# Optimization experiments

Measured on AMD Instinct MI355X. Metric: run time of the kernel, lower is better.

Reference implementation:

```python
"""Two layers of a hybrid diffusion / flow-matching trunk with parallel head groups, run for a context pass and for a denoising step that share the same weights.

Each layer has three pre-RMSNorm sub-layers, all adaLN-modulated (shift, scale, gate from SiLU(cond) @ w_mod + b_mod):
  1) half-step SwiGLU FFN (residual weight 1/2),
  2) token mixing with parallel head groups: one combined input projection whose columns are split among
     A) differential attention (4 heads, two 64-d q/k maps per head, 128-d values, learned lambda, per-head RMSNorm),
     B) short gated convolution (256 channels, y = B * conv3(C * h), centred depthwise width-3),
     C) chunked spatial-gating MLP (4 groups x 64 channels, u * (W_s v + b), 128x128 position mixing per group, bidirectional),
     outputs concatenated into one output projection,
  3) half-step SwiGLU FFN (residual weight 1/2).
A final RMSNorm closes the trunk.

Context tokens (no position) are modulated by c_ctx and read only context tokens. Latent tokens (grid of width GRID_W,
2-D axial rotary on attention q/k) are modulated by c; their attention queries use ONE softmax per map over
[cached context keys ; latent keys]; convolution and chunk-MLP see the latent sequence alone.

Inputs:
  x_prompt (BATCH, SEQ, D_MODEL)              context tokens of group (i)
  x_sample (DEC_BATCH, DEC_SEQ, D_MODEL)      noisy latent tokens of group (ii)
  cache_k  (DEC_BATCH, DEPTH, ATTN_HEADS, PAST_LEN, 2*ATTN_DH)  cached context keys [k1|k2] per layer
  cache_v  (DEC_BATCH, DEPTH, ATTN_HEADS, PAST_LEN, 2*ATTN_DH)  cached context values per layer
  c        (DEC_BATCH, D_MODEL)               conditioning vectors of the denoising requests
  c_ctx    (D_MODEL,)                         learned conditioning vector for context tokens
  weights stacked over DEPTH.
Outputs (tuple): (y_prompt (BATCH, SEQ, D_MODEL), y_sample (DEC_BATCH, DEC_SEQ, D_MODEL),
  new_k (BATCH, DEPTH, ATTN_HEADS, SEQ, 2*ATTN_DH), new_v (BATCH, DEPTH, ATTN_HEADS, SEQ, 2*ATTN_DH))
"""
import math
import jax, jax.numpy as jnp
from jax import lax

D_MODEL = 1024
BATCH = 16
SEQ = 256
DEPTH = 2
DEC_BATCH = 8
DEC_SEQ = 1024
PAST_LEN = 256

GRID_W = 64
MIX_WIDTH = D_MODEL
ATTN_HEADS = 4
ATTN_DH = 64
ATTN_WIDTH = ATTN_HEADS * 2 * ATTN_DH
CONV_CH = MIX_WIDTH // 4
CHUNK = 128
CHUNK_GROUPS = 4
CHUNK_CH = MIX_WIDTH // 4
CHUNK_GDIM = CHUNK_CH // CHUNK_GROUPS
D_FF = 2816
N_MOD = 9
Q_BLOCK = 128
ROPE_BASE = 10000.0
ROPE_FREQS = ATTN_DH // 4
QKV_W = ATTN_HEADS * 2 * ATTN_DH
IN_SPLITS = (QKV_W, 2 * QKV_W, 3 * QKV_W,
             3 * QKV_W + CONV_CH, 3 * QKV_W + 2 * CONV_CH, 3 * QKV_W + 3 * CONV_CH,
             3 * QKV_W + 3 * CONV_CH + CHUNK_CH)
IN_WIDTH = 3 * QKV_W + 3 * CONV_CH + 2 * CHUNK_CH


def rms_norm(x, g, eps=1e-6):
    xf = x.astype(jnp.float32)
    y = xf * lax.rsqrt(jnp.mean(xf * xf, axis=-1, keepdims=True) + eps)
    return (y * g.astype(jnp.float32)).astype(x.dtype)


def swiglu(h, w_gu, w_d):
    g, u = jnp.split(h @ w_gu, 2, axis=-1)
    return (jax.nn.silu(g) * u) @ w_d


def axial_rope_tables(n_tokens):
    n_rows = n_tokens // GRID_W
    row = jnp.repeat(jnp.arange(n_rows, dtype=jnp.float32), GRID_W)
    col = jnp.tile(jnp.arange(GRID_W, dtype=jnp.float32), n_rows)
    inv = ROPE_BASE ** (-jnp.arange(ROPE_FREQS, dtype=jnp.float32) / ROPE_FREQS)
    ang = jnp.concatenate([row[:, None] * inv, col[:, None] * inv], axis=-1)
    return jnp.cos(ang), jnp.sin(ang)


def apply_rope(x, cos, sin):
    cos = cos[:, None, :].astype(x.dtype)
    sin = sin[:, None, :].astype(x.dtype)
    x1, x2 = jnp.split(x, 2, axis=-1)
    return jnp.concatenate([x1 * cos - x2 * sin, x2 * cos + x1 * sin], axis=-1)


def diff_attention(q, k, v, lam):
    B, H, Sq = q.shape[:3]
    nb = Sq // Q_BLOCK
    qb = q.reshape(B, H, nb, Q_BLOCK, 2, ATTN_DH).transpose(2, 0, 1, 3, 4, 5)
    scale = ATTN_DH ** -0.5

    def one_block(q_blk):
        s = jnp.einsum('bhqmd,bhkmd->bhmqk', q_blk, k).astype(jnp.float32) * scale
        p = jax.nn.softmax(s, axis=-1)
        a = p[:, :, 0] - lam * p[:, :, 1]
        return jnp.einsum('bhqk,bhkd->bhqd', a.astype(v.dtype), v)

    o = lax.map(one_block, qb)
    return o.transpose(1, 2, 0, 3, 4).reshape(B, H, Sq, 2 * ATTN_DH)


def token_mixers(h, p, layer_idx, rope, ctx_kv):
    B, S, _ = h.shape
    z = h @ p['w_in']
    q, k, v, gb, gc, hc, u, vc = jnp.split(z, IN_SPLITS, axis=-1)

    q = q.reshape(B, S, ATTN_HEADS, 2, ATTN_DH).transpose(0, 2, 1, 3, 4)
    k = k.reshape(B, S, ATTN_HEADS, 2, ATTN_DH).transpose(0, 2, 1, 3, 4)
    v = v.reshape(B, S, ATTN_HEADS, 2 * ATTN_DH).transpose(0, 2, 1, 3)
    if rope is None:
        keys, vals = k, v
        new_kv = (k.reshape(B, ATTN_HEADS, S, 2 * ATTN_DH), v)
    else:
        cos, sin = rope
        q = apply_rope(q, cos, sin)
        k = apply_rope(k, cos, sin)
        ck, cv = ctx_kv
        P = ck.shape[2]
        keys = jnp.concatenate([ck.reshape(B, ATTN_HEADS, P, 2, ATTN_DH).astype(k.dtype), k], axis=2)
        vals = jnp.concatenate([cv.astype(v.dtype), v], axis=2)
        new_kv = None
    lam_p = p['attn_lam'].astype(jnp.float32)
    lam_init = 0.8 - 0.6 * math.exp(-0.3 * layer_idx)
    lam = jnp.exp(jnp.sum(lam_p[0] * lam_p[1])) - jnp.exp(jnp.sum(lam_p[2] * lam_p[3])) + lam_init
    o = diff_attention(q, keys, vals, lam)
    o = rms_norm(o, p['attn_subln_g'][:, None, :]) * (1.0 - lam_init)
    y_attn = o.transpose(0, 2, 1, 3).reshape(B, S, ATTN_WIDTH)

    xc = gc * hc
    xp = jnp.pad(xc, ((0, 0), (1, 1), (0, 0)))
    w = p['conv_w']
    y_conv = gb * (w[0] * xp[:, :-2] + w[1] * xp[:, 1:-1] + w[2] * xp[:, 2:])

    nck = S // CHUNK
    vr = vc.reshape(B, nck, CHUNK, CHUNK_GROUPS, CHUNK_GDIM)
    sp = jnp.einsum('gpq,bnqgc->bnpgc', p['chunk_ws'], vr) + p['chunk_b'].T[None, None, :, :, None]
    y_chunk = u * sp.reshape(B, S, CHUNK_CH)

    y = jnp.concatenate([y_attn, y_conv, y_chunk], axis=-1) @ p['w_out']
    return y, new_kv


def trunk_layer(x, cond, p, layer_idx, rope, ctx_kv):
    m = jax.nn.silu(cond) @ p['w_mod'] + p['b_mod']
    sh1, sc1, g1, sh2, sc2, g2, sh3, sc3, g3 = jnp.split(m[:, None, :], N_MOD, axis=-1)
    h = rms_norm(x, p['norm_g'][0]) * (1.0 + sc1) + sh1
    x = x + 0.5 * g1 * swiglu(h, p['ffn1_w_gu'], p['ffn1_w_d'])
    h = rms_norm(x, p['norm_g'][1]) * (1.0 + sc2) + sh2
    y, new_kv = token_mixers(h, p, layer_idx, rope, ctx_kv)
    x = x + g2 * y
    h = rms_norm(x, p['norm_g'][2]) * (1.0 + sc3) + sh3
    x = x + 0.5 * g3 * swiglu(h, p['ffn2_w_gu'], p['ffn2_w_d'])
    return x, new_kv


def setup_inputs(seed: int = 0) -> dict:
    key = jax.random.key(seed)
    ks = jax.random.split(key, 24)
    f32 = jnp.float32

    def nrm(k, shape, scale):
        return jax.random.normal(k, shape, f32) * scale

    D, F = D_MODEL, D_FF
    return {
        "x_prompt": nrm(ks[0], (BATCH, SEQ, D), 1.0),
        "x_sample": nrm(ks[1], (DEC_BATCH, DEC_SEQ, D), 1.0),
        "cache_k": nrm(ks[2], (DEC_BATCH, DEPTH, ATTN_HEADS, PAST_LEN, 2 * ATTN_DH), 1.0),
        "cache_v": nrm(ks[3], (DEC_BATCH, DEPTH, ATTN_HEADS, PAST_LEN, 2 * ATTN_DH), 1.0),
        "c": nrm(ks[4], (DEC_BATCH, D), 1.0),
        "c_ctx": nrm(ks[5], (D,), 1.0),
        "w_mod": nrm(ks[6], (DEPTH, D, N_MOD * D), 0.5 * D ** -0.5),
        "b_mod": nrm(ks[7], (DEPTH, N_MOD * D), 0.02),
        "norm_g": 1.0 + nrm(ks[8], (DEPTH, 3, D), 0.02),
        "ffn1_w_gu": nrm(ks[9], (DEPTH, D, 2 * F), D ** -0.5),
        "ffn1_w_d": nrm(ks[10], (DEPTH, F, D), F ** -0.5),
        "ffn2_w_gu": nrm(ks[11], (DEPTH, D, 2 * F), D ** -0.5),
        "ffn2_w_d": nrm(ks[12], (DEPTH, F, D), F ** -0.5),
        "w_in": nrm(ks[13], (DEPTH, D, IN_WIDTH), D ** -0.5),
        "w_out": nrm(ks[14], (DEPTH, MIX_WIDTH, D), MIX_WIDTH ** -0.5),
        "attn_lam": nrm(ks[15], (DEPTH, 4, ATTN_DH), 0.1),
        "attn_subln_g": 1.0 + nrm(ks[16], (DEPTH, ATTN_HEADS, 2 * ATTN_DH), 0.02),
        "conv_w": nrm(ks[17], (DEPTH, 3, CONV_CH), 3 ** -0.5),
        "chunk_ws": nrm(ks[18], (DEPTH, CHUNK_GROUPS, CHUNK, CHUNK), CHUNK ** -0.5),
        "chunk_b": 1.0 + nrm(ks[19], (DEPTH, CHUNK_GROUPS, CHUNK), 0.1),
        "final_norm_g": 1.0 + nrm(ks[20], (D,), 0.02),
    }


def reference(x_prompt, x_sample, cache_k, cache_v, c, c_ctx, w_mod, b_mod, norm_g,
              ffn1_w_gu, ffn1_w_d, ffn2_w_gu, ffn2_w_d, w_in, w_out, attn_lam,
              attn_subln_g, conv_w, chunk_ws, chunk_b, final_norm_g):
    def layer_params(l):
        return dict(w_mod=w_mod[l], b_mod=b_mod[l], norm_g=norm_g[l],
                    ffn1_w_gu=ffn1_w_gu[l], ffn1_w_d=ffn1_w_d[l],
                    ffn2_w_gu=ffn2_w_gu[l], ffn2_w_d=ffn2_w_d[l],
                    w_in=w_in[l], w_out=w_out[l], attn_lam=attn_lam[l],
                    attn_subln_g=attn_subln_g[l], conv_w=conv_w[l],
                    chunk_ws=chunk_ws[l], chunk_b=chunk_b[l])

    xp = x_prompt
    ks_list, vs_list = [], []
    cond_ctx = c_ctx[None, :]
    for l in range(DEPTH):
        xp, (k_l, v_l) = trunk_layer(xp, cond_ctx, layer_params(l), l, None, None)
        ks_list.append(k_l)
        vs_list.append(v_l)
    y_prompt = rms_norm(xp, final_norm_g)
    new_k = jnp.stack(ks_list, axis=1)
    new_v = jnp.stack(vs_list, axis=1)

    xs = x_sample
    rope = axial_rope_tables(xs.shape[1])
    for l in range(DEPTH):
        xs, _ = trunk_layer(xs, c, layer_params(l), l, rope, (cache_k[:, l], cache_v[:, l]))
    y_sample = rms_norm(xs, final_norm_g)

    return (y_prompt, y_sample, new_k, new_v)
```

## Files before the change

### kernel.hip

```cpp
#include <hip/hip_runtime.h>
#include <hip/hip_cooperative_groups.h>
#include <cstdio>
#include <cstdint>
namespace cg = cooperative_groups;
namespace pg8 {
#define PG8_LAS __attribute__((address_space(3)))
typedef unsigned short bf16_t;
typedef short bf16x8 __attribute__((ext_vector_type(8)));
typedef float f32x4 __attribute__((ext_vector_type(4)));
typedef unsigned u32x4 __attribute__((ext_vector_type(4)));
constexpr int BM = 256, BK = 64, HALF = 128, HTB = HALF * BK * 2  , STAGE_BYTES = 8 * HTB, NXCD = 8, WGM = 8;

__host__ __device__ __forceinline__ int lds_byte(int r, int c) { const int st = (r >> 4) * 2 + (c >> 5), rr = r & 15, cc = c & 31, ob = rr * 64 + cc * 2; return st * 1024 + (ob ^ (((ob >> 9) & 1) << 5)); }
__host__ __device__ __forceinline__ void stage_rc(int b, int& R, int& C) { const int st = b / 1024, sb = b % 1024, swz = sb ^ (((sb >> 9) & 1) << 5); R = (st >> 1) * 16 + swz / 64; C = (st & 1) * 32 + (swz % 64) / 2; }
__host__ __device__ __forceinline__ int perm32(int rho) { const int n = rho >> 4, i = rho & 15; return 8 * (i >> 2) + 4 * n + (i & 3); }

struct Unit { int pm, pn; };
struct Gemm { const bf16_t* A; const bf16_t* Bt; int M, N, K; };

struct StaticOrder {
    int nM, nN, nwg, G, c;
    __host__ __device__ void init(int M, int N, int G_, int c_) { nM = M / BM; nN = N / BM; nwg = nM * nN; G = G_; c = c_; }
    __host__ __device__ void initmn(int nM_, int nN_, int G_, int c_) { nM = nM_; nN = nN_; nwg = nM * nN; G = G_; c = c_; }
    __host__ __device__ bool next(int i, Unit& u) const {
        const long L = (long)i * G + c; if (L >= nwg) return false;
        int wgid = (int)L; { const int q = nwg / NXCD, r = nwg % NXCD, xcd = wgid % NXCD, off = wgid / NXCD; wgid = (xcd < r ? xcd * (q + 1) : r * (q + 1) + (xcd - r) * q) + off; }
        const int nig = WGM * nN, gid = wgid / nig, fm = gid * WGM, gsz = (nM - fm) < WGM ? (nM - fm) : WGM;
        u.pm = fm + ((wgid % nig) % gsz); u.pn = (wgid % nig) / gsz; return true;
    }
    __device__ __forceinline__ void a_ready(const Unit&) const {}
    __device__ __forceinline__ void done(const Unit&) const {}
};

__device__ __forceinline__ unsigned cvt_pk_bf16(float lo, float hi) { unsigned r; asm volatile("v_cvt_pk_bf16_f32 %0, %1, %2" : "=v"(r) : "v"(lo), "v"(hi)); return r; }
typedef float f32x2 __attribute__((ext_vector_type(2)));
template <class Epi, class Sched, bool ALIGN_EPI = false, bool SP2 = false, int MB = 4>
__device__ __forceinline__ void gemm_phase(PG8_LAS unsigned char* lds, const Gemm g, const Sched& S, const Epi& E, int tid) {
    asm volatile("" : "+v"(tid));
    const int wid = __builtin_amdgcn_readfirstlane(tid >> 6), lane = tid & 63, wr = wid >> 2, wc = wid & 3, fr = lane & 15, fq = lane >> 4;
    const int K = g.K, nt = K / BK;
    const bool lightw = SP2 && MB == 3 && wid >= 6;
    unsigned voffA[2], voffB[2];
#pragma unroll
    for (int i = 0; i < 2; ++i) { int R, C; stage_rc(tid * 16 + i * 8192, R, C); const int Rb = Epi::PERM ? ((R & ~31) + perm32(R & 31)) : R;
        const int Ra = MB == 4 ? R : R - 16 * (R >> 6);
        voffA[i] = (unsigned)(Ra * K + C) * 2u; voffB[i] = (unsigned)(Rb * K + C) * 2u; }
    const size_t kstep = (size_t)(BK * 2);
    const size_t hstep = (size_t)HALF * K * 2;
    const size_t tstep = 2 * hstep;
    const size_t hstepA = (size_t)(32 * MB) * K * 2, tstepA = 2 * hstepA;
    const unsigned ldsw = (unsigned)wid * 1024u;
    const int aoff = lds_byte(wr * 64 + fr, fq * 8), boff = lds_byte(wc * 32 + fr, fq * 8);
#define PG8_SA(b, h) (((b) * 2 + (h)) * HTB)
#define PG8_SB(b, h) ((4 + (b) * 2 + (h)) * HTB)
#define PG8_STAGE(bufoff, gbase, voff) do { _Pragma("unroll") for (int _i = 0; _i < 2; ++_i) \
        __builtin_amdgcn_global_load_lds((const unsigned*)((const char*)(gbase) + (voff)[_i]), (PG8_LAS unsigned*)(lds + (bufoff) + ldsw + _i * 8192), 16, 0, 0); } while (0)
#define PG8_LDA(dst, b, h) do { _Pragma("unroll") for (int m = 0; m < MB; ++m) _Pragma("unroll") for (int k = 0; k < 2; ++k) dst[m][k] = *(const PG8_LAS bf16x8*)(lds + PG8_SA(b, h) + aoff + m * 2048 + k * 1024); } while (0)
#define PG8_LDB(dst, b, h) do { _Pragma("unroll") for (int n = 0; n < 2; ++n) _Pragma("unroll") for (int k = 0; k < 2; ++k) dst[n][k] = *(const PG8_LAS bf16x8*)(lds + PG8_SB(b, h) + boff + n * 2048 + k * 1024); } while (0)
#define PG8_MMA(ai, bj, At, Bt) do { __builtin_amdgcn_s_setprio(1); _Pragma("unroll") for (int m = 0; m < MB; ++m) _Pragma("unroll") for (int n = 0; n < 2; ++n) _Pragma("unroll") for (int k = 0; k < 2; ++k) \
        acc[ai][bj][m][n] = __builtin_amdgcn_mfma_f32_16x16x32_bf16(Bt[n][k], At[m][k], acc[ai][bj][m][n], 0, 0, 0); __builtin_amdgcn_s_setprio(0); } while (0)
#define PG8_WAIT_V(n) asm volatile("s_waitcnt vmcnt(" #n ")" ::: "memory")
#define PG8_STAGE_A(bufoff, gbase, voff) do { if (!lightw) PG8_STAGE(bufoff, gbase, voff); } while (0)
#define PG8_WAIT_VL(n, nl) do { if (lightw) asm volatile("s_waitcnt vmcnt(" #nl ")" ::: "memory"); else asm volatile("s_waitcnt vmcnt(" #n ")" ::: "memory"); } while (0)
#define PG8_WAIT_L(n) asm volatile("s_waitcnt lgkmcnt(" #n ")" ::: "memory")
#define PG8_BAR __builtin_amdgcn_s_barrier()
#define PG8_SCHED __builtin_amdgcn_sched_barrier(0)
    Unit cur, nxt; int ui = 0;
    if (!S.next(0, cur)) return;
    PG8_LAS float* tabs = (PG8_LAS float*)(lds + STAGE_BYTES + 1024);
    if constexpr (Epi::HAS_TAB) { typename Epi::Pre p0_ = E.pre_load(cur, tid); E.pre_store(p0_, tabs, tid); }
    f32x4 acc[2][2][4][2];
#pragma unroll
    for (int a = 0; a < 2; ++a)
#pragma unroll
        for (int b = 0; b < 2; ++b)
#pragma unroll
            for (int m = 0; m < 4; ++m)
#pragma unroll
                for (int n = 0; n < 2; ++n) acc[a][b][m][n] = (f32x4){0.f, 0.f, 0.f, 0.f};
    bf16x8 At[4][2], B0[2][2], B1[2][2];
    const char* cA = (const char*)g.A + (size_t)cur.pm * tstepA; const char* cB = (const char*)g.Bt + (size_t)cur.pn * tstep;
    S.a_ready(cur);
    if constexpr (SP2) {
        PG8_STAGE(PG8_SB(0, 0), cB, voffB); PG8_STAGE(PG8_SB(0, 1), cB + hstep, voffB); PG8_STAGE_A(PG8_SA(0, 0), cA, voffA); PG8_STAGE_A(PG8_SA(0, 1), cA + hstepA, voffA);
        if (wr == 1) PG8_BAR;
        PG8_WAIT_VL(2, 0); PG8_BAR;
        PG8_STAGE(PG8_SB(1, 0), cB + kstep, voffB); PG8_STAGE_A(PG8_SA(1, 0), cA + kstep, voffA); PG8_STAGE(PG8_SB(1, 1), cB + hstep + kstep, voffB);
        PG8_WAIT_VL(6, 4); PG8_BAR;
    } else {
        PG8_STAGE(PG8_SB(0, 0), cB, voffB); PG8_STAGE(PG8_SA(0, 0), cA, voffA); PG8_STAGE(PG8_SB(0, 1), cB + hstep, voffB); PG8_STAGE(PG8_SA(0, 1), cA + hstepA, voffA);
        if (wr == 1) PG8_BAR;
        PG8_WAIT_V(4); PG8_BAR;
        PG8_STAGE(PG8_SB(1, 0), cB + kstep, voffB); PG8_STAGE(PG8_SA(1, 0), cA + kstep, voffA); PG8_STAGE(PG8_SB(1, 1), cB + hstep + kstep, voffB);
        PG8_WAIT_V(6); PG8_BAR;
    }
    for (;;) {
        const bool has_next = S.next(ui + 1, nxt);
        const char* nA = has_next ? (const char*)g.A + (size_t)nxt.pm * tstepA : cA; const char* nB = has_next ? (const char*)g.Bt + (size_t)nxt.pn * tstep : cB;
        for (int t = 0; t < nt; t += 2) {
            const bool last = (t == nt - 2);
            const char* a1 = cA + (size_t)(t + 1) * kstep;
            const char* a2 = last ? nA : cA + (size_t)(t + 2) * kstep; const char* b2 = last ? nB : cB + (size_t)(t + 2) * kstep;
            const char* a3 = a2 + kstep; const char* b3 = b2 + kstep;
            if (last && has_next) S.a_ready(nxt);
            if constexpr (SP2) {
            PG8_LDB(B0, 0, 0); PG8_LDB(B1, 0, 1); PG8_SCHED; PG8_LDA(At, 0, 0); PG8_STAGE_A(PG8_SA(1, 1), a1 + hstepA, voffA);
            PG8_WAIT_VL(8, 4); PG8_WAIT_L(0); PG8_BAR; PG8_MMA(0, 0, At, B0); PG8_MMA(0, 1, At, B1); PG8_BAR; PG8_SCHED;
            PG8_LDA(At, 0, 1); PG8_STAGE(PG8_SB(0, 0), b2, voffB); PG8_STAGE(PG8_SB(0, 1), b2 + hstep, voffB); PG8_STAGE_A(PG8_SA(0, 0), a2, voffA);
            PG8_WAIT_VL(8, 4); PG8_WAIT_L(0); PG8_BAR; PG8_MMA(1, 0, At, B0); PG8_MMA(1, 1, At, B1); PG8_BAR; PG8_SCHED;
            PG8_LDB(B0, 1, 0); PG8_LDB(B1, 1, 1); PG8_SCHED; PG8_LDA(At, 1, 0); PG8_STAGE_A(PG8_SA(0, 1), a2 + hstepA, voffA);
            PG8_WAIT_VL(8, 4); PG8_WAIT_L(0); PG8_BAR; PG8_MMA(0, 0, At, B0); PG8_MMA(0, 1, At, B1); PG8_BAR; PG8_SCHED;
            PG8_LDA(At, 1, 1); PG8_STAGE(PG8_SB(1, 0), b3, voffB); PG8_STAGE(PG8_SB(1, 1), b3 + hstep, voffB); PG8_STAGE_A(PG8_SA(1, 0), a3, voffA);
            PG8_WAIT_VL(8, 4); PG8_WAIT_L(0); PG8_BAR; PG8_MMA(1, 0, At, B0); PG8_MMA(1, 1, At, B1); PG8_BAR; PG8_SCHED;
            } else {
            PG8_LDB(B0, 0, 0); PG8_SCHED; PG8_LDA(At, 0, 0); PG8_STAGE(PG8_SA(1, 1), a1 + hstepA, voffA);
            PG8_WAIT_L(8); PG8_BAR; PG8_WAIT_L(0); PG8_MMA(0, 0, At, B0); PG8_BAR; PG8_SCHED;
            PG8_LDB(B1, 0, 1); PG8_STAGE(PG8_SB(0, 0), b2, voffB);
            PG8_BAR; PG8_WAIT_L(0); PG8_MMA(0, 1, At, B1); PG8_BAR;
            PG8_LDA(At, 0, 1); PG8_STAGE(PG8_SA(0, 0), a2, voffA);
            PG8_BAR; PG8_WAIT_L(0); PG8_MMA(1, 0, At, B0); PG8_BAR; PG8_SCHED;
            PG8_STAGE(PG8_SB(0, 1), b2 + hstep, voffB);
            PG8_WAIT_V(6); PG8_BAR; PG8_MMA(1, 1, At, B1); PG8_BAR;
            PG8_LDB(B0, 1, 0); PG8_SCHED; PG8_LDA(At, 1, 0); PG8_STAGE(PG8_SA(0, 1), a2 + hstepA, voffA);
            PG8_WAIT_L(8); PG8_BAR; PG8_WAIT_L(0); PG8_MMA(0, 0, At, B0); PG8_BAR; PG8_SCHED;
            PG8_LDB(B1, 1, 1); PG8_STAGE(PG8_SB(1, 0), b3, voffB);
            PG8_BAR; PG8_WAIT_L(0); PG8_MMA(0, 1, At, B1); PG8_BAR;
            PG8_LDA(At, 1, 1); PG8_STAGE(PG8_SA(1, 0), a3, voffA);
            PG8_BAR; PG8_WAIT_L(0); PG8_MMA(1, 0, At, B0); PG8_BAR; PG8_SCHED;
            PG8_STAGE(PG8_SB(1, 1), b3 + hstep, voffB);
            PG8_WAIT_V(6); PG8_BAR; PG8_MMA(1, 1, At, B1); PG8_BAR;
            }
        }
        if constexpr (ALIGN_EPI) { if (wr == 0) PG8_BAR; }
        if constexpr (Epi::HAS_TAB) {
            typename Epi::Pre pn_; if (has_next) pn_ = E.pre_load(nxt, tid);
            E(acc, cur, wr, wc, fr, fq, tabs + (ui & 1) * Epi::TABSZ);
            if (has_next) E.pre_store(pn_, tabs + ((ui + 1) & 1) * Epi::TABSZ, tid);
            S.done(cur);
        } else
        if constexpr (!Epi::AFTER_DRAIN) { E(acc, cur, wr, wc, fr, fq); S.done(cur); }
        if (!has_next) break;
#pragma unroll
        for (int a = 0; a < 2; ++a)
#pragma unroll
            for (int b = 0; b < 2; ++b)
#pragma unroll
                for (int m = 0; m < 4; ++m)
#pragma unroll
                    for (int n = 0; n < 2; ++n) acc[a][b][m][n] = (f32x4){0.f, 0.f, 0.f, 0.f};
        cur = nxt; cA = nA; cB = nB; ++ui;
        if constexpr (ALIGN_EPI) { if (wr == 1) PG8_BAR; }
    }
    PG8_WAIT_V(0);
    if constexpr (!ALIGN_EPI) { if (wr == 0) PG8_BAR; }
    PG8_BAR;
    if constexpr (Epi::AFTER_DRAIN) { E.fused(acc, cur, wr, wc, fr, fq, lds, wid, lane); S.done(cur); }
#undef PG8_SA
#undef PG8_SB
#undef PG8_STAGE
#undef PG8_LDA
#undef PG8_LDB
#undef PG8_MMA
#undef PG8_WAIT_V
#undef PG8_WAIT_VL
#undef PG8_STAGE_A
#undef PG8_WAIT_L
#undef PG8_BAR
#undef PG8_SCHED
}
}

constexpr int D = 1024, FF = 2816, NGU = 5632, NIN = 2816;
constexpr int M_CTX = 4096, M = 12288;
constexpr int NMOD = 9216;
constexpr size_t MiB = 1u << 20;
constexpr size_t WS_MOD = 1 * MiB, WS_ROPE = 1 * MiB + 768 * 1024, WS_W = 2 * MiB;
constexpr size_t W_GU1 = 0, W_D1 = 11534336, W_IN = 17301504, W_OUT = 23068672, W_GU2 = 25165824, W_D2 = 36700160, W_LAYER = 42467328;
constexpr size_t WS_X = WS_W + 2 * W_LAYER;
constexpr size_t WS_H = WS_X + (size_t)M * D * 4;
constexpr size_t WS_Y = WS_H + (size_t)M * D * 2;
constexpr size_t WS_ACT = WS_Y + (size_t)M * D * 2;
constexpr size_t WS_END = WS_ACT + (size_t)M * FF * 2;
constexpr size_t WS_BIAS = WS_END;
constexpr int NBIAS = NGU + NIN + NGU, BOFF_GU1 = 0, BOFF_IN = NGU, BOFF_GU2 = NGU + NIN;
constexpr size_t WS_PSS = WS_BIAS + (size_t)2 * 9 * NBIAS * 4;
constexpr size_t WS_END2 = WS_PSS + (size_t)M * 16 * 4;
constexpr int LDS_BYTES = 147456;
constexpr int NTHREADS = 512;

#define LAS __attribute__((address_space(3)))
typedef unsigned short bf16;
typedef unsigned v4u __attribute__((ext_vector_type(4)));
typedef unsigned v2u __attribute__((ext_vector_type(2)));
typedef float f32x4 __attribute__((ext_vector_type(4)));
typedef short bf16x8 __attribute__((ext_vector_type(8)));
typedef short s16x4 __attribute__((ext_vector_type(4)));

struct Args { const float* in[21]; float* out; unsigned char* ws; };
typedef const __attribute__((address_space(4))) Args* KArgs;
__device__ __forceinline__ int lane_id_fresh() { int l; asm volatile("v_mbcnt_lo_u32_b32 %0, -1, 0\n\tv_mbcnt_hi_u32_b32 %0, -1, %0" : "=v"(l)); return l; }
__device__ __forceinline__ KArgs kargs() { KArgs p = (KArgs)__builtin_amdgcn_kernarg_segment_ptr(); asm volatile("" : "+s"(p)); return p; }

__device__ __forceinline__ unsigned pk2(float lo, float hi) { return pg8::cvt_pk_bf16(lo, hi); }
__device__ __forceinline__ v4u pack8(f32x4 a, f32x4 b) { v4u w; w.x = pk2(a[0], a[1]); w.y = pk2(a[2], a[3]); w.z = pk2(b[0], b[1]); w.w = pk2(b[2], b[3]); return w; }
__device__ __forceinline__ float bflo(unsigned u) { return __uint_as_float(u << 16); }
__device__ __forceinline__ float bfhi(unsigned u) { return __uint_as_float(u & 0xffff0000u); }
__device__ __forceinline__ float wave_sum(float v) {
#pragma unroll
    for (int o = 1; o < 64; o <<= 1) v += __shfl_xor(v, o);
    return v;
}
__device__ __forceinline__ float xmax16_32(float v) {
    auto a = __builtin_amdgcn_permlane16_swap(__float_as_uint(v), __float_as_uint(v), false, false); v = fmaxf(__uint_as_float(a[0]), __uint_as_float(a[1]));
    auto b = __builtin_amdgcn_permlane32_swap(__float_as_uint(v), __float_as_uint(v), false, false); return fmaxf(__uint_as_float(b[0]), __uint_as_float(b[1]));
}
__device__ __forceinline__ float xsum16_32(float v) {
    auto a = __builtin_amdgcn_permlane16_swap(__float_as_uint(v), __float_as_uint(v), false, false); v = __uint_as_float(a[0]) + __uint_as_float(a[1]);
    auto b = __builtin_amdgcn_permlane32_swap(__float_as_uint(v), __float_as_uint(v), false, false); return __uint_as_float(b[0]) + __uint_as_float(b[1]);
}
__device__ __forceinline__ float silu_f(float x) { return x * __builtin_amdgcn_rcpf(1.f + __builtin_amdgcn_exp2f(-1.4426950408889634f * x)); }

__device__ __forceinline__ void load_rstd(const float* PSS, int row0, int fq, float (&rstd)[2][4]) {
#pragma unroll
    for (int ai = 0; ai < 2; ++ai)
#pragma unroll
        for (int m = 0; m < 4; ++m) {
            const f32x4 t = *((const f32x4*)(PSS + (unsigned)(row0 + ai * 128 + m * 16) * 16) + fq);
            rstd[ai][m] = (t[0] + t[1]) + (t[2] + t[3]);
        }
#pragma unroll
    for (int ai = 0; ai < 2; ++ai)
#pragma unroll
        for (int m = 0; m < 4; ++m) {
            float q = rstd[ai][m]; q += __shfl_xor(q, 16); q += __shfl_xor(q, 32);
            rstd[ai][m] = 1.f / sqrtf(q * (1.f / D) + 1e-6f);
        }
}
struct TabPre { f32x4 a, b, c, d; };
__device__ __forceinline__ TabPre tab_pre_load(const unsigned char* ws, int bias_off, const pg8::Unit& u, int tid) {
    TabPre p;
    if (tid < 256) { const f32x4* pp = (const f32x4*)((const float*)(ws + WS_PSS) + (unsigned)(u.pm * 256 + tid) * 16); p.a = pp[0]; p.b = pp[1]; p.c = pp[2]; p.d = pp[3]; }
    else { const int cond = u.pm < 16 ? 0 : 1 + ((u.pm - 16) >> 2);
        p.a[0] = ((const float*)(ws + WS_BIAS))[(unsigned)(bias_off + cond * NBIAS + u.pn * 256 + (tid - 256))]; p.b = p.a; p.c = p.a; p.d = p.a; }
    return p;
}
__device__ __forceinline__ void tab_pre_store(const TabPre& p, LAS float* tab, int tid) {
    if (tid < 256) { const f32x4 t = (p.a + p.b) + (p.c + p.d); tab[tid] = 1.f / sqrtf(((t[0] + t[1]) + (t[2] + t[3])) * (1.f / D) + 1e-6f); }
    else tab[tid] = p.a[0];
}
struct EpiSwiglu {
    static constexpr bool PERM = true, AFTER_DRAIN = false, HAS_TAB = true; static constexpr int TABSZ = 512;
    typedef TabPre Pre;
    unsigned char* ws; int bias_off;
    __device__ __forceinline__ Pre pre_load(const pg8::Unit& u, int tid) const { return tab_pre_load(ws, bias_off, u, tid); }
    __device__ __forceinline__ void pre_store(const Pre& p, LAS float* tab, int tid) const { tab_pre_store(p, tab, tid); }
    __device__ __forceinline__ void operator()(const f32x4 (&acc)[2][2][4][2], const pg8::Unit& u, int wr, int wc, int fr, int fq, const LAS float* tab) const {
        bf16* ACT = (bf16*)(ws + WS_ACT);
        const int row0 = u.pm * 256 + wr * 64 + fr, j0 = u.pn * 128 + wc * 32 + 8 * fq;
        const LAS float* bp = tab + 256 + wc * 32 + 8 * fq;
        const f32x4 bg0 = *(const LAS f32x4*)bp, bg1 = *(const LAS f32x4*)(bp + 4), bu0 = *(const LAS f32x4*)(bp + 128), bu1 = *(const LAS f32x4*)(bp + 132);
#pragma unroll
        for (int ai = 0; ai < 2; ++ai)
#pragma unroll
            for (int m = 0; m < 4; ++m) {
                bf16* p = ACT + (unsigned)((row0 + ai * 128 + m * 16) * FF + j0);
                const float r = tab[wr * 64 + ai * 128 + m * 16 + fr];
                const f32x4 g0 = acc[ai][0][m][0] * r + bg0, g1 = acc[ai][0][m][1] * r + bg1, u0 = acc[ai][1][m][0] * r + bu0, u1 = acc[ai][1][m][1] * r + bu1;
                f32x4 o0, o1;
#pragma unroll
                for (int e = 0; e < 4; ++e) { o0[e] = silu_f(g0[e]) * u0[e]; o1[e] = silu_f(g1[e]) * u1[e]; }
                *(v4u*)p = pack8(o0, o1);
            }
    }
};
struct EpiRes {
    static constexpr bool PERM = true, AFTER_DRAIN = false, HAS_TAB = false;
    const float* in_ctx; const float* in_lat; unsigned char* ws; const float* gnext; int gate_off, sc_off; float gs;
    __device__ __forceinline__ void operator()(const f32x4 (&acc)[2][2][4][2], const pg8::Unit& u, int wr, int wc, int fr, int fq) const {
        const int cond = u.pm < 16 ? 0 : 1 + ((u.pm - 16) >> 2);
        float* out = (float*)(ws + WS_X); bf16* XA = (bf16*)(ws + WS_H); float* PSS = (float*)(ws + WS_PSS);
        const float* gp = (const float*)(ws + WS_MOD) + gate_off + (unsigned)cond * NMOD;
        const float* scp = (const float*)(ws + WS_MOD) + sc_off + (unsigned)cond * NMOD;
        const float* base = u.pm < 16 ? in_ctx : in_lat;
        const int row0 = u.pm * 256 + wr * 64 + fr, col0 = u.pn * 256 + wc * 32 + 8 * fq;
        float ss[2][4];
#pragma unroll
        for (int bj = 0; bj < 2; ++bj) {
            const int cb = col0 + bj * 128;
            const f32x4 gv0 = *(const f32x4*)(gp + cb) * gs, gv1 = *(const f32x4*)(gp + cb + 4) * gs;
            f32x4 an0 = (f32x4){0.f, 0.f, 0.f, 0.f}, an1 = an0;
            if (gnext) { an0 = *(const f32x4*)(gnext + cb) * (*(const f32x4*)(scp + cb) + 1.f); an1 = *(const f32x4*)(gnext + cb + 4) * (*(const f32x4*)(scp + cb + 4) + 1.f); }
#pragma unroll
            for (int ai = 0; ai < 2; ++ai)
#pragma unroll
                for (int m = 0; m < 4; ++m) {
                    const unsigned off = (unsigned)(row0 + ai * 128 + m * 16) * D + cb;
                    const f32x4 b0 = *(const f32x4*)(base + off), b1 = *(const f32x4*)(base + off + 4);
                    const f32x4 o0 = b0 + gv0 * acc[ai][bj][m][0], o1 = b1 + gv1 * acc[ai][bj][m][1];
                    *(f32x4*)(out + off) = o0; *(f32x4*)(out + off + 4) = o1;
                    if (gnext) {
                        const float q = ((o0[0] * o0[0] + o0[1] * o0[1]) + (o0[2] * o0[2] + o0[3] * o0[3])) + ((o1[0] * o1[0] + o1[1] * o1[1]) + (o1[2] * o1[2] + o1[3] * o1[3]));
                        ss[ai][m] = bj == 0 ? q : ss[ai][m] + q;
                        *(v4u*)(XA + off) = pack8(o0 * an0, o1 * an1);
                    }
                    if (m & 1) asm volatile("" ::: "memory");
                }
        }
        if (gnext) {
#pragma unroll
            for (int ai = 0; ai < 2; ++ai)
#pragma unroll
                for (int m = 0; m < 4; ++m) {
                    const float q = xsum16_32(ss[ai][m]);
                    if (fq == 0) PSS[(unsigned)(row0 + ai * 128 + m * 16) * 16 + u.pn * 4 + wc] = q;
                }
        }
    }
};
struct EpiRes3 {
    static constexpr bool PERM = true, AFTER_DRAIN = false, HAS_TAB = false;
    const float* in_ctx; const float* in_lat; unsigned char* ws; const float* gnext; int gate_off, sc_off; float gs;
    __device__ __forceinline__ void operator()(const f32x4 (&acc)[2][2][4][2], const pg8::Unit& u, int wr, int wc, int fr, int fq) const {
        float* out = (float*)(ws + WS_X); bf16* XA = (bf16*)(ws + WS_H); float* PSS = (float*)(ws + WS_PSS);
        const float* gp0 = (const float*)(ws + WS_MOD) + gate_off;
        const float* scp0 = (const float*)(ws + WS_MOD) + sc_off;
        const int rb0 = u.pm * 192 + wr * 48, col0 = u.pn * 256 + wc * 32 + 8 * fq;
        float ss[2][3];
#pragma unroll
        for (int bj = 0; bj < 2; ++bj) {
            const int cb = col0 + bj * 128;
            f32x4 gn0 = (f32x4){0.f, 0.f, 0.f, 0.f}, gn1 = gn0;
            if (gnext) { gn0 = *(const f32x4*)(gnext + cb); gn1 = *(const f32x4*)(gnext + cb + 4); }
#pragma unroll
            for (int ai = 0; ai < 2; ++ai)
#pragma unroll
                for (int m = 0; m < 3; ++m) {
                    const int rb = rb0 + ai * 96 + m * 16;
                    const int cond = rb < M_CTX ? 0 : 1 + ((rb - M_CTX) >> 10);
                    const float* base = rb < M_CTX ? in_ctx : in_lat;
                    const float* gp = gp0 + (unsigned)(cond * NMOD + cb);
                    const f32x4 gv0 = *(const f32x4*)gp * gs, gv1 = *(const f32x4*)(gp + 4) * gs;
                    const unsigned off = (unsigned)((rb + fr) * D + cb);
                    const f32x4 b0 = *(const f32x4*)(base + off), b1 = *(const f32x4*)(base + off + 4);
                    const f32x4 o0 = b0 + gv0 * acc[ai][bj][m][0], o1 = b1 + gv1 * acc[ai][bj][m][1];
                    *(f32x4*)(out + off) = o0; *(f32x4*)(out + off + 4) = o1;
                    if (gnext) {
                        const float* sp = scp0 + (unsigned)(cond * NMOD + cb);
                        const f32x4 an0 = gn0 * (*(const f32x4*)sp + 1.f), an1 = gn1 * (*(const f32x4*)(sp + 4) + 1.f);
                        const float q = ((o0[0] * o0[0] + o0[1] * o0[1]) + (o0[2] * o0[2] + o0[3] * o0[3])) + ((o1[0] * o1[0] + o1[1] * o1[1]) + (o1[2] * o1[2] + o1[3] * o1[3]));
                        ss[ai][m] = bj == 0 ? q : ss[ai][m] + q;
                        *(v4u*)(XA + off) = pack8(o0 * an0, o1 * an1);
                    }
                }
        }
        if (gnext) {
#pragma unroll
            for (int ai = 0; ai < 2; ++ai)
#pragma unroll
                for (int m = 0; m < 3; ++m) {
                    const float q = xsum16_32(ss[ai][m]);
                    if (fq == 0) PSS[(unsigned)(rb0 + ai * 96 + m * 16 + fr) * 16 + u.pn * 4 + wc] = q;
                }
        }
    }
};
struct EpiWin {
    static constexpr bool PERM = true, AFTER_DRAIN = false, HAS_TAB = true; static constexpr int TABSZ = 512;
    typedef TabPre Pre;
    unsigned char* ws; float* newk; int layer;
    __device__ __forceinline__ Pre pre_load(const pg8::Unit& u, int tid) const { return tab_pre_load(ws, layer * 9 * NBIAS + BOFF_IN, u, tid); }
    __device__ __forceinline__ void pre_store(const Pre& p, LAS float* tab, int tid) const { tab_pre_store(p, tab, tid); }
    __device__ __forceinline__ void operator()(const f32x4 (&acc)[2][2][4][2], const pg8::Unit& u, int wr, int wc, int fr, int fq, const LAS float* tab) const {
        bf16* Z = (bf16*)(ws + WS_ACT); float* newv = newk + 16 * 2 * 4 * 256 * 128;
        const float* rc = (const float*)(ws + WS_ROPE); const float* rs = rc + 1024;
        const int pn = u.pn, pm = u.pm; const bool lat = pm >= 16;
        const int row0 = pm * 256 + wr * 64 + fr;
        const LAS float* bp = tab + 256 + wc * 32 + 8 * fq;
        const LAS float* rp = tab + wr * 64 + fr;
#define WIN_BV() const f32x4 bv00 = *(const LAS f32x4*)bp, bv01 = *(const LAS f32x4*)(bp + 4), bv10 = *(const LAS f32x4*)(bp + 128), bv11 = *(const LAS f32x4*)(bp + 132)
        if (pn < 4) {
            const int lc = 256 * pn + 64 * wc + 8 * fq;
#pragma unroll
            for (int ai = 0; ai < 2; ++ai)
#pragma unroll
                for (int m = 0; m < 4; ++m) {
                    const int row = row0 + ai * 128 + m * 16; const float r = rp[ai * 128 + m * 16]; WIN_BV();
                    f32x4 a0 = acc[ai][0][m][0] * r + bv00, a1 = acc[ai][0][m][1] * r + bv01, b0 = acc[ai][1][m][0] * r + bv10, b1 = acc[ai][1][m][1] * r + bv11;
                    if (lat) {
                        const int t = (row - M_CTX) & 1023; const int pos = fq < 2 ? (t >> 6) : (t & 63);
                        const float* cp = rc + pos * 16 + 8 * (fq & 1); const float* sp = rs + pos * 16 + 8 * (fq & 1);
                        const f32x4 c0 = *(const f32x4*)cp, c1 = *(const f32x4*)(cp + 4), s0 = *(const f32x4*)sp, s1 = *(const f32x4*)(sp + 4);
                        const f32x4 na0 = a0 * c0 - b0 * s0, na1 = a1 * c1 - b1 * s1, nb0 = b0 * c0 + a0 * s0, nb1 = b1 * c1 + a1 * s1;
                        a0 = na0; a1 = na1; b0 = nb0; b1 = nb1;
                    }
                    bf16* zp = Z + (unsigned)(row * NIN + lc);
                    *(v4u*)zp = pack8(a0, a1); *(v4u*)(zp + 32) = pack8(b0, b1);
                    if (!lat && pn >= 2) {
                        const int kc = lc - 512, hh = kc >> 7, dd = kc & 127;
                        float* kp = newk + (unsigned)((((pm * 2 + layer) * 4 + hh) * 256 + (row & 255)) * 128 + dd);
                        *(f32x4*)kp = a0; *(f32x4*)(kp + 4) = a1; *(f32x4*)(kp + 32) = b0; *(f32x4*)(kp + 36) = b1;
                    }
                    asm volatile("" ::: "memory");
                }
        } else {
            const int col = 256 * pn + 32 * wc + 8 * fq;
#pragma unroll
            for (int ai = 0; ai < 2; ++ai)
#pragma unroll
                for (int m = 0; m < 4; ++m) {
                    const int row = row0 + ai * 128 + m * 16; const float r = rp[ai * 128 + m * 16]; WIN_BV();
                    const f32x4 a0 = acc[ai][0][m][0] * r + bv00, a1 = acc[ai][0][m][1] * r + bv01, b0 = acc[ai][1][m][0] * r + bv10, b1 = acc[ai][1][m][1] * r + bv11;
                    bf16* zp = Z + (unsigned)(row * NIN + col);
                    *(v4u*)zp = pack8(a0, a1); *(v4u*)(zp + 128) = pack8(b0, b1);
                    if (!lat && pn < 6) {
                        const int vc = col - 1024, hh = vc >> 7, dd = vc & 127;
                        float* vp = newv + (unsigned)((((pm * 2 + layer) * 4 + hh) * 256 + (row & 255)) * 128 + dd);
                        *(f32x4*)vp = a0; *(f32x4*)(vp + 4) = a1; *(f32x4*)(vp + 256 * 128) = b0; *(f32x4*)(vp + 256 * 128 + 4) = b1;
                    }
                    asm volatile("" ::: "memory");
                }
        }
    }
};

__device__ __forceinline__ int cond_of_row(int r) { return r < M_CTX ? 0 : 1 + ((r - M_CTX) >> 10); }
__device__ __forceinline__ TabPre tab_pre_load3(const unsigned char* ws, int bias_off, const pg8::Unit& u, int tid) {
    TabPre p;
    if (tid < 256) { const int t = tid < 192 ? tid : 191; const f32x4* pp = (const f32x4*)((const float*)(ws + WS_PSS) + (unsigned)(u.pm * 192 + t) * 16); p.a = pp[0]; p.b = pp[1]; p.c = pp[2]; p.d = pp[3]; }
    else { const float* bb = (const float*)(ws + WS_BIAS) + (unsigned)(bias_off + u.pn * 256 + (tid - 256));
        p.a[0] = bb[(unsigned)(cond_of_row(u.pm * 192) * NBIAS)]; p.b = p.a; p.b[0] = bb[(unsigned)(cond_of_row(u.pm * 192 + 191) * NBIAS)]; p.c = p.a; p.d = p.a; }
    return p;
}
__device__ __forceinline__ void tab_pre_store3(const TabPre& p, LAS float* tab, int tid) {
    if (tid < 256) { if (tid < 192) { const f32x4 t = (p.a + p.b) + (p.c + p.d); tab[tid] = 1.f / sqrtf(((t[0] + t[1]) + (t[2] + t[3])) * (1.f / D) + 1e-6f); } }
    else { tab[tid] = p.a[0]; tab[tid + 256] = p.b[0]; }
}
struct EpiWin3 {
    static constexpr bool PERM = true, AFTER_DRAIN = false, HAS_TAB = true; static constexpr int TABSZ = 768;
    typedef TabPre Pre;
    unsigned char* ws; float* newk; int layer;
    __device__ __forceinline__ Pre pre_load(const pg8::Unit& u, int tid) const { return tab_pre_load3(ws, layer * 9 * NBIAS + BOFF_IN, u, tid); }
    __device__ __forceinline__ void pre_store(const Pre& p, LAS float* tab, int tid) const { tab_pre_store3(p, tab, tid); }
    __device__ __forceinline__ void operator()(const f32x4 (&acc)[2][2][4][2], const pg8::Unit& u, int wr, int wc, int fr, int fq, const LAS float* tab) const {
        bf16* Z = (bf16*)(ws + WS_ACT); float* newv = newk + 16 * 2 * 4 * 256 * 128;
        const float* rc = (const float*)(ws + WS_ROPE); const float* rs = rc + 1024;
        const int pn = u.pn;
        const int rb0 = u.pm * 192 + wr * 48, cond_lo = cond_of_row(u.pm * 192);
        const LAS float* bp0 = tab + 256 + wc * 32 + 8 * fq;
        const LAS float* rp = tab + wr * 48 + fr;
#define WIN3_BV() const LAS float* bp = bp0 + (cond_of_row(rb) != cond_lo ? 256 : 0); const f32x4 bv00 = *(const LAS f32x4*)bp, bv01 = *(const LAS f32x4*)(bp + 4), bv10 = *(const LAS f32x4*)(bp + 128), bv11 = *(const LAS f32x4*)(bp + 132)
        if (pn < 4) {
            const int lc = 256 * pn + 64 * wc + 8 * fq;
#pragma unroll
            for (int ai = 0; ai < 2; ++ai)
#pragma unroll
                for (int m = 0; m < 3; ++m) {
                    const int rb = rb0 + ai * 96 + m * 16, row = rb + fr; const bool lat = rb >= M_CTX;
                    const float r = rp[ai * 96 + m * 16]; WIN3_BV();
                    f32x4 a0 = acc[ai][0][m][0] * r + bv00, a1 = acc[ai][0][m][1] * r + bv01, b0 = acc[ai][1][m][0] * r + bv10, b1 = acc[ai][1][m][1] * r + bv11;
                    if (lat) {
                        const int t = (row - M_CTX) & 1023; const int pos = fq < 2 ? (t >> 6) : (t & 63);
                        const float* cp = rc + pos * 16 + 8 * (fq & 1); const float* sp = rs + pos * 16 + 8 * (fq & 1);
                        const f32x4 c0 = *(const f32x4*)cp, c1 = *(const f32x4*)(cp + 4), s0 = *(const f32x4*)sp, s1 = *(const f32x4*)(sp + 4);
                        const f32x4 na0 = a0 * c0 - b0 * s0, na1 = a1 * c1 - b1 * s1, nb0 = b0 * c0 + a0 * s0, nb1 = b1 * c1 + a1 * s1;
                        a0 = na0; a1 = na1; b0 = nb0; b1 = nb1;
                    }
                    bf16* zp = Z + (unsigned)(row * NIN + lc);
                    *(v4u*)zp = pack8(a0, a1); *(v4u*)(zp + 32) = pack8(b0, b1);
                    if (!lat && pn >= 2) {
                        const int kc = lc - 512, hh = kc >> 7, dd = kc & 127;
                        float* kp = newk + (unsigned)(((((row >> 8) * 2 + layer) * 4 + hh) * 256 + (row & 255)) * 128 + dd);
                        *(f32x4*)kp = a0; *(f32x4*)(kp + 4) = a1; *(f32x4*)(kp + 32) = b0; *(f32x4*)(kp + 36) = b1;
                    }
                    asm volatile("" ::: "memory");
                }
        } else {
            const int col = 256 * pn + 32 * wc + 8 * fq;
#pragma unroll
            for (int ai = 0; ai < 2; ++ai)
#pragma unroll
                for (int m = 0; m < 3; ++m) {
                    const int rb = rb0 + ai * 96 + m * 16, row = rb + fr; const bool lat = rb >= M_CTX;
                    const float r = rp[ai * 96 + m * 16]; WIN3_BV();
                    const f32x4 a0 = acc[ai][0][m][0] * r + bv00, a1 = acc[ai][0][m][1] * r + bv01, b0 = acc[ai][1][m][0] * r + bv10, b1 = acc[ai][1][m][1] * r + bv11;
                    bf16* zp = Z + (unsigned)(row * NIN + col);
                    *(v4u*)zp = pack8(a0, a1); *(v4u*)(zp + 128) = pack8(b0, b1);
                    if (!lat && pn < 6) {
                        const int vc = col - 1024, hh = vc >> 7, dd = vc & 127;
                        float* vp = newv + (unsigned)(((((row >> 8) * 2 + layer) * 4 + hh) * 256 + (row & 255)) * 128 + dd);
                        *(f32x4*)vp = a0; *(f32x4*)(vp + 4) = a1; *(f32x4*)(vp + 256 * 128) = b0; *(f32x4*)(vp + 256 * 128 + 4) = b1;
                    }
                    asm volatile("" ::: "memory");
                }
        }
#undef WIN3_BV
    }
};

__device__ __forceinline__ void p0_mod(LAS unsigned char* lds, KArgs A, int tid) {
    LAS float* sc = (LAS float*)lds;
    LAS float* red = (LAS float*)(lds + 36864);
    for (int idx = tid; idx < 9 * 1024; idx += NTHREADS) { const int c = idx >> 10, k = idx & 1023; const float x = c == 0 ? A->in[5][k] : A->in[4][(c - 1) * 1024 + k]; sc[idx] = x / (1.f + __expf(-x)); }
    __syncthreads();
    float* MOD = (float*)(A->ws + WS_MOD);
    for (int it = blockIdx.x; it < 256; it += gridDim.x) {
        const int l = it >> 7, col0 = (it & 127) * 72;
        if (tid < 504) {
            const int kg = tid / 18, c4 = tid % 18;
// ... 377 lines not shown
    for (;;) {
        sum = 0u; cnt = 0u; mine = 0u;
#pragma unroll
        for (unsigned j = 0; j < 16; ++j) { const unsigned c = xb_ld(&bar[XB_XCNT(j)]); sum += c; cnt += (c > 0u) ? 1u : 0u; mine = (j == x) ? c : mine; }
        if (sum == G) break;
        __builtin_amdgcn_s_sleep(1);
        if ((++sp & 255u) == 0u) { if (xb_ld(&bar[XB_TMO])) break; if (sp > XB_SPIN_CAP) { atomicAdd(&bar[XB_TMO], 1u); break; } }
    }
    nloc = mine > 0u ? mine : 1u; nx = cnt > 0u ? cnt : 1u;
}

__device__ __forceinline__ void xcd_barrier(const XcdBarrier& b, bool leader) {
    asm volatile("s_waitcnt vmcnt(0)" ::: "memory");
    __syncthreads();
    if (leader) {
        unsigned* bar = b.bar;
        __builtin_amdgcn_s_waitcnt(0);
        unsigned nloc = b.st[0], nx = b.st[1];
        if (nloc == 0u) { xcd_barrier_complete(bar, b.x, nloc, nx); b.st[0] = nloc; b.st[1] = nx; }
        const unsigned old = xb_add(&bar[XB_XSUB(b.x)], 1u);
        const unsigned gen = old / nloc;
        if (old + 1u == (gen + 1u) * nloc) {
            __builtin_amdgcn_fence(__ATOMIC_RELEASE, "agent");
            asm volatile("s_waitcnt vmcnt(0)" ::: "memory");
            const unsigned og = xb_add(&bar[XB_TOP], 1u);
            const unsigned tg = og / nx;
            if (og + 1u == (tg + 1u) * nx) xb_add(&bar[XB_TOPGEN], 1u);
            else XB_SPIN(xb_ld(&bar[XB_TOPGEN]) == tg, bar);
            __builtin_amdgcn_fence(__ATOMIC_ACQUIRE, "agent");
            xb_add(&bar[XB_XGEN(b.x)], 1u);
            asm volatile("s_waitcnt vmcnt(0)" ::: "memory");
        } else {
            XB_SPIN(xb_ld(&bar[XB_XGEN(b.x)]) == gen, bar);
            __builtin_amdgcn_fence(__ATOMIC_ACQUIRE, "agent");
            asm volatile("s_waitcnt vmcnt(0)" ::: "memory");
        }
    }
    __syncthreads();
}

#ifndef PHMASK
#define PHMASK 0xffff
#endif
#define PH(k) ((PHMASK >> (k)) & 1)
#ifndef PROBE
#define PROBE 0
#endif
#define GSYNC() do { XcdBarrier b_; b_.bar = (unsigned*)kargs()->ws; { unsigned x_ = bar_x; asm volatile("" : "+s"(x_)); b_.x = x_; } b_.st = (volatile LAS unsigned*)(lds + 131072); xcd_barrier(b_, TID() == 0); } while (0)
__global__ void __launch_bounds__(NTHREADS, 2) fwd_megakernel(Args A_byval) {
    extern __shared__ __attribute__((aligned(16))) unsigned char lds_raw[];
    LAS unsigned char* lds = (LAS unsigned char*)lds_raw;
    cg::grid_group grid = cg::this_grid();
    const int wid_s = __builtin_amdgcn_readfirstlane((int)threadIdx.x >> 6);
#define TID() (wid_s * 64 + lane_id_fresh())
    const int G = gridDim.x, bx = blockIdx.x;
    const int vcu = (G % 8 == 0) ? (bx % 8) * (G / 8) + bx / 8 : bx;
#define WAVE() wid_s
#define WSP(off) (kargs()->ws + (off))
#define INP(i) (kargs()->in[i])

    { const int t_ = TID(); if (t_ < 64) ((LAS unsigned*)(lds + 131072))[t_] = 0u; }
    __syncthreads();
    const unsigned bar_x = xcd_barrier_post((unsigned*)WSP(0), (volatile LAS unsigned*)(lds + 131072), TID() == 0).x;
    if (kargs()->ws == nullptr) grid.sync();

    if (PH(0)) p0_mod(lds, kargs(), TID());
    if (bx == G - 1) {
        float* RC = (float*)WSP(WS_ROPE);
        for (int idx = TID(); idx < 1024; idx += NTHREADS) {
            const int pos = idx >> 4, i = idx & 15;
            const float inv = exp2f(-(float)i * (13.287712379549449f / 16.f));
            float rev = (float)pos * inv * 0.15915494309189535f; rev -= floorf(rev);
            RC[idx] = __builtin_amdgcn_cosf(rev); RC[1024 + idx] = __builtin_amdgcn_sinf(rev);
        }
    }
    if (PH(1)) p0_weights(lds, kargs(), vcu * 8 + WAVE(), G * 8, WAVE(), (TID() & 63));
    GSYNC();
    bias_phase(lds, kargs(), bx, G, TID(), WAVE(), (TID() & 63));
    xa_phase(INP(0), INP(1) - (size_t)M_CTX * D, INP(8), (const float*)WSP(WS_MOD), 1, (bf16*)WSP(WS_H), (float*)WSP(WS_PSS), vcu * 8 + WAVE(), G * 8, (TID() & 63));
    GSYNC();

    for (int l = 0; l < 2; ++l) {
        for (int half = 0; half < 2; ++half) {
            if (PH(3)) {   pg8::Gemm g{(const bf16*)WSP(WS_H), (const bf16*)WSP(WS_W + (size_t)l * W_LAYER + (half ? W_GU2 : W_GU1)), M, NGU, D}; pg8::StaticOrder S; S.init(M, NGU, G, bx);
                EpiSwiglu E{WSP(0), l * 9 * NBIAS + (half ? BOFF_GU2 : BOFF_GU1)};
                pg8::gemm_phase<EpiSwiglu, pg8::StaticOrder, true, true>(lds, g, S, E, TID()); }
            GSYNC();
            if (PH(4)) {   const bool first = (l == 0 && half == 0);
                float* X = (float*)WSP(WS_X);
                const float* in_ctx = first ? INP(0) : X;
                const float* in_lat = first ? INP(1) - (size_t)M_CTX * D : X;
                const bool has_next = (half == 0) || (l == 0);
                const int ln = half == 0 ? l : l + 1;
                const float* gnext = has_next ? INP(8) + (size_t)(ln * 3 + (half == 0 ? 1 : 0)) * D : nullptr;
                const int sc_off = ln * 9 * NMOD + (half == 0 ? 4 : 1) * 1024;
                pg8::Gemm g{(const bf16*)WSP(WS_ACT), (const bf16*)WSP(WS_W + (size_t)l * W_LAYER + (half ? W_D2 : W_D1)), M, D, FF}; pg8::StaticOrder S; S.initmn(M / 192, D / 256, G, bx);
                EpiRes3 E{in_ctx, in_lat, WSP(0), gnext, l * 9 * NMOD + (half ? 8 : 2) * 1024, sc_off, 0.5f};
                pg8::gemm_phase<EpiRes3, pg8::StaticOrder, true, true, 3>(lds, g, S, E, TID()); }
            GSYNC();
            if (half == 0) {
                if (PH(5)) {   pg8::Gemm g{(const bf16*)WSP(WS_H), (const bf16*)WSP(WS_W + (size_t)l * W_LAYER + W_IN), M, NIN, D}; pg8::StaticOrder S; S.initmn(M / 192, NIN / 256, G, bx);
                    float* newk = kargs()->out + (size_t)M * D;
                    EpiWin3 E{WSP(0), newk, l};
                    pg8::gemm_phase<EpiWin3, pg8::StaticOrder, true, true, 3>(lds, g, S, E, TID()); }
                GSYNC();
                if (PH(6)) mixer_phase(lds, kargs(), l, vcu, G, TID(), WAVE(), (TID() & 63));
                if (PROBE == 3) mixer_phase(lds, kargs(), l, vcu, G, TID(), WAVE(), (TID() & 63));
                GSYNC();
                if (PH(7)) {   float* X = (float*)WSP(WS_X);
                    pg8::Gemm g{(const bf16*)WSP(WS_Y), (const bf16*)WSP(WS_W + (size_t)l * W_LAYER + W_OUT), M, D, D}; pg8::StaticOrder S; S.initmn(M / 192, D / 256, G, bx);
                    EpiRes3 E{X, X, WSP(0), INP(8) + (size_t)(l * 3 + 2) * D, l * 9 * NMOD + 5 * 1024, l * 9 * NMOD + 7 * 1024, 1.0f};
                    pg8::gemm_phase<EpiRes3, pg8::StaticOrder, true, true, 3>(lds, g, S, E, TID()); }
                GSYNC();
            }
        }
    }
    final_norm((const float*)WSP(WS_X), INP(20), kargs()->out, vcu * 8 + WAVE(), G * 8, (TID() & 63));
}

extern "C" void kernel_launch(void* const* d_in, const int* in_sizes, int n_in, void* d_out, int out_size, void* d_ws, size_t ws_size, hipStream_t stream) {
    static int grid = 0;
    if (grid == 0) {
        if (n_in != 21 || ws_size < WS_END2) { fprintf(stderr, "kernel_launch: need 21 inputs and >= %zu bytes of workspace; got %d, %zu\n", (size_t)WS_END2, n_in, ws_size); grid = -1; return; }
        int dev = 0, cus = 0, per_cu = 0;
        hipGetDevice(&dev);
        hipDeviceGetAttribute(&cus, hipDeviceAttributeMultiprocessorCount, dev);
        if (hipFuncSetAttribute((const void*)fwd_megakernel, hipFuncAttributeMaxDynamicSharedMemorySize, LDS_BYTES) != hipSuccess) { fprintf(stderr, "kernel_launch: hipFuncSetAttribute failed\n"); grid = -1; return; }
        if (hipOccupancyMaxActiveBlocksPerMultiprocessor(&per_cu, (const void*)fwd_megakernel, NTHREADS, LDS_BYTES) != hipSuccess || per_cu < 1) { fprintf(stderr, "kernel_launch: occupancy query gave %d\n", per_cu); per_cu = 1; }
        (void)hipGetLastError();
        grid = cus * per_cu;
    }
    if (grid < 0) return;
    if (hipMemsetAsync(d_ws, 0, 65536, stream) != hipSuccess) { fprintf(stderr, "kernel_launch: memset of barrier words failed\n"); return; }
    Args a{};
    for (int i = 0; i < 21; ++i) a.in[i] = (const float*)d_in[i];
    a.out = (float*)d_out; a.ws = (unsigned char*)d_ws;
    void* args[] = {&a};
    hipError_t e = hipLaunchCooperativeKernel((const void*)fwd_megakernel, dim3(grid), dim3(NTHREADS), args, LDS_BYTES, stream);
    if (e != hipSuccess) fprintf(stderr, "cooperative launch failed: %s (grid %d)\n", hipGetErrorString(e), grid);
}
```

Before: 1.403 ms.

## Split gate/up GEMM into main 256-row tiles plus a thin-tile tail pass

The SwiGLU gate/up GEMM now runs its first 46 row panels with full 256-row tiles. The remaining rows go through a second pass that uses 64-row tiles (MB=1), so the tail work spreads more evenly across workgroups and reduces wave-quantization idle time. To support this, the light-wave and A-row-offset logic is generalised to any MB<4, and a templated SwiGLU epilogue indexes the thinner tiles. The cost is an extra scheduling pass and lower arithmetic intensity on the tail tiles.

New measurement: 1.378 ms. About the same (-1.7%).

```diff
diff --git a/kernel.hip b/kernel.hip
--- a/kernel.hip
+++ b/kernel.hip
@@ -39,11 +39,11 @@
     asm volatile("" : "+v"(tid));
     const int wid = __builtin_amdgcn_readfirstlane(tid >> 6), lane = tid & 63, wr = wid >> 2, wc = wid & 3, fr = lane & 15, fq = lane >> 4;
     const int K = g.K, nt = K / BK;
-    const bool lightw = SP2 && MB == 3 && wid >= 6;
+    const bool lightw = SP2 && MB < 4 && wid >= 2 * MB;
     unsigned voffA[2], voffB[2];
 #pragma unroll
     for (int i = 0; i < 2; ++i) { int R, C; stage_rc(tid * 16 + i * 8192, R, C); const int Rb = Epi::PERM ? ((R & ~31) + perm32(R & 31)) : R;
-        const int Ra = MB == 4 ? R : R - 16 * (R >> 6);
+        const int Ra = MB == 4 ? R : R - (64 - 16 * MB) * (R >> 6);
         voffA[i] = (unsigned)(Ra * K + C) * 2u; voffB[i] = (unsigned)(Rb * K + C) * 2u; }
     const size_t kstep = (size_t)(BK * 2);
     const size_t hstep = (size_t)HALF * K * 2;
@@ -186,6 +186,7 @@
 constexpr size_t WS_PSS = WS_BIAS + (size_t)2 * 9 * NBIAS * 4;
 constexpr size_t WS_END2 = WS_PSS + (size_t)M * 16 * 4;
 constexpr int LDS_BYTES = 147456;
+constexpr int GU_MAIN_PANELS = 46, GU_TMB = 1;
 constexpr int NTHREADS = 512;
 
 #define LAS __attribute__((address_space(3)))
@@ -265,6 +266,42 @@
             for (int m = 0; m < 4; ++m) {
                 bf16* p = ACT + (unsigned)((row0 + ai * 128 + m * 16) * FF + j0);
                 const float r = tab[wr * 64 + ai * 128 + m * 16 + fr];
+                const f32x4 g0 = acc[ai][0][m][0] * r + bg0, g1 = acc[ai][0][m][1] * r + bg1, u0 = acc[ai][1][m][0] * r + bu0, u1 = acc[ai][1][m][1] * r + bu1;
+                f32x4 o0, o1;
+#pragma unroll
+                for (int e = 0; e < 4; ++e) { o0[e] = silu_f(g0[e]) * u0[e]; o1[e] = silu_f(g1[e]) * u1[e]; }
+                *(v4u*)p = pack8(o0, o1);
+            }
+    }
+};
+__device__ __forceinline__ int cond_of_row(int r) { return r < M_CTX ? 0 : 1 + ((r - M_CTX) >> 10); }
+template <int TMB> struct EpiSwigluT {
+    static constexpr bool PERM = true, AFTER_DRAIN = false, HAS_TAB = true; static constexpr int TABSZ = 512;
+    typedef TabPre Pre;
+    unsigned char* ws; int bias_off; int row_base;
+    __device__ __forceinline__ Pre pre_load(const pg8::Unit& u, int tid) const {
+        TabPre p; const int r0 = row_base + 64 * TMB * u.pm;
+        if (tid < 256) { const int t = tid < 64 * TMB ? tid : 64 * TMB - 1; const f32x4* pp = (const f32x4*)((const float*)(ws + WS_PSS) + (unsigned)(r0 + t) * 16); p.a = pp[0]; p.b = pp[1]; p.c = pp[2]; p.d = pp[3]; }
+        else { p.a[0] = ((const float*)(ws + WS_BIAS))[(unsigned)(bias_off + cond_of_row(r0) * NBIAS + u.pn * 256 + (tid - 256))]; p.b = p.a; p.c = p.a; p.d = p.a; }
+        return p;
+    }
+    __device__ __forceinline__ void pre_store(const Pre& p, LAS float* tab, int tid) const {
+        if (tid < 256) { if (tid < 64 * TMB) { const f32x4 t = (p.a + p.b) + (p.c + p.d); tab[tid] = 1.f / sqrtf(((t[0] + t[1]) + (t[2] + t[3])) * (1.f / D) + 1e-6f); } }
+        else tab[tid] = p.a[0];
+    }
+    __device__ __forceinline__ void operator()(const f32x4 (&acc)[2][2][4][2], const pg8::Unit& u, int wr, int wc, int fr, int fq, const LAS float* tab) const {
+        bf16* ACT = (bf16*)(ws + WS_ACT);
+        const int rl0 = wr * 16 * TMB + fr, j0 = u.pn * 128 + wc * 32 + 8 * fq;
+        const int r0 = row_base + 64 * TMB * u.pm;
+        const LAS float* bp = tab + 256 + wc * 32 + 8 * fq;
+        const f32x4 bg0 = *(const LAS f32x4*)bp, bg1 = *(const LAS f32x4*)(bp + 4), bu0 = *(const LAS f32x4*)(bp + 128), bu1 = *(const LAS f32x4*)(bp + 132);
+#pragma unroll
+        for (int ai = 0; ai < 2; ++ai)
+#pragma unroll
+            for (int m = 0; m < TMB; ++m) {
+                const int rl = rl0 + ai * 32 * TMB + m * 16;
+                bf16* p = ACT + (unsigned)((r0 + rl) * FF + j0);
+                const float r = tab[rl];
                 const f32x4 g0 = acc[ai][0][m][0] * r + bg0, g1 = acc[ai][0][m][1] * r + bg1, u0 = acc[ai][1][m][0] * r + bu0, u1 = acc[ai][1][m][1] * r + bu1;
                 f32x4 o0, o1;
 #pragma unroll
@@ -423,7 +460,6 @@
     }
 };
 
-__device__ __forceinline__ int cond_of_row(int r) { return r < M_CTX ? 0 : 1 + ((r - M_CTX) >> 10); }
 __device__ __forceinline__ TabPre tab_pre_load3(const unsigned char* ws, int bias_off, const pg8::Unit& u, int tid) {
     TabPre p;
     if (tid < 256) { const int t = tid < 192 ? tid : 191; const f32x4* pp = (const f32x4*)((const float*)(ws + WS_PSS) + (unsigned)(u.pm * 192 + t) * 16); p.a = pp[0]; p.b = pp[1]; p.c = pp[2]; p.d = pp[3]; }
@@ -967,9 +1003,12 @@
 
     for (int l = 0; l < 2; ++l) {
         for (int half = 0; half < 2; ++half) {
-            if (PH(3)) {   pg8::Gemm g{(const bf16*)WSP(WS_H), (const bf16*)WSP(WS_W + (size_t)l * W_LAYER + (half ? W_GU2 : W_GU1)), M, NGU, D}; pg8::StaticOrder S; S.init(M, NGU, G, bx);
+            if (PH(3)) {   pg8::Gemm g{(const bf16*)WSP(WS_H), (const bf16*)WSP(WS_W + (size_t)l * W_LAYER + (half ? W_GU2 : W_GU1)), M, NGU, D}; pg8::StaticOrder S; S.initmn(GU_MAIN_PANELS, NGU / 256, G, bx);
                 EpiSwiglu E{WSP(0), l * 9 * NBIAS + (half ? BOFF_GU2 : BOFF_GU1)};
-                pg8::gemm_phase<EpiSwiglu, pg8::StaticOrder, true, true>(lds, g, S, E, TID()); }
+                pg8::gemm_phase<EpiSwiglu, pg8::StaticOrder, true, true>(lds, g, S, E, TID());
+                pg8::Gemm g2{(const bf16*)WSP(WS_H) + (size_t)GU_MAIN_PANELS * 256 * D, g.Bt, M, NGU, D}; pg8::StaticOrder S2; S2.initmn((M - GU_MAIN_PANELS * 256) / (64 * GU_TMB), NGU / 256, G, (bx + 12) % G);
+                EpiSwigluT<GU_TMB> E2{WSP(0), l * 9 * NBIAS + (half ? BOFF_GU2 : BOFF_GU1), GU_MAIN_PANELS * 256};
+                pg8::gemm_phase<EpiSwigluT<GU_TMB>, pg8::StaticOrder, true, true, GU_TMB>(lds, g2, S2, E2, TID()); }
             GSYNC();
             if (PH(4)) {   const bool first = (l == 0 && half == 0);
                 float* X = (float*)WSP(WS_X);
```
